# Performance work log

Hardware: AMD Instinct MI355X
Metric: run time of the kernel (lower is better)

## Reference

```python
"""Hybrid decoder trunk: parallel head groups (Hymba-style) of stick-breaking attention and differential attention.

Each layer is one pre-RMSNorm mixer sub-layer. A single combined input projection produces the
q/k/v/gate columns of both head groups. The stick-breaking group has no positional encoding. The
differential group uses partial rotary on the first quarter of each q/k head dim. Each group's
output is multiplied by its own SiLU gate path, the groups are concatenated and passed through one
output projection, then added to the residual. A per-layer input embedding p[i] is then projected to
D_MODEL, gated by a sigmoid of the normalised residual, and added. A final RMSNorm closes the trunk.

Inputs:  x (BATCH, SEQ, D_MODEL) f32, p (DEPTH, BATCH, SEQ, 256) f32, plus weights.
Output:  (BATCH, SEQ, D_MODEL).
"""
import math
import jax, jax.numpy as jnp
from jax import lax
import numpy as np

D_MODEL = 2048
BATCH = 8
SEQ = 2048
DEPTH = 1

D_MIX = D_MODEL
SB_HEADS = 8
SB_HEAD_DIM = 128
SB_WIDTH = SB_HEADS * SB_HEAD_DIM
DF_HEADS = 8
DF_QK_DIM = 64
DF_V_DIM = 2 * DF_QK_DIM
DF_WIDTH = DF_HEADS * DF_V_DIM
ROPE_DIM = DF_QK_DIM // 4
ROPE_THETA = 500000.0
PLE_DIM = 256
Q_BLOCK = 128
NORM_EPS = 1e-6
SUBLN_EPS = 1e-5
LAMBDA_STD = 0.1
IN_SIZES = (SB_WIDTH, SB_WIDTH, SB_WIDTH, SB_WIDTH,
            DF_HEADS * 2 * DF_QK_DIM, DF_HEADS * 2 * DF_QK_DIM,
            DF_WIDTH, DF_WIDTH)
IN_COLS = sum(IN_SIZES)


def rmsnorm(x, g, eps=NORM_EPS):
    xf = x.astype(jnp.float32)
    y = xf * lax.rsqrt(jnp.mean(xf * xf, axis=-1, keepdims=True) + eps)
    return (y * g.astype(jnp.float32)).astype(x.dtype)


def partial_rope(x, pos):
    half = ROPE_DIM // 2
    inv_freq = ROPE_THETA ** (-jnp.arange(0, ROPE_DIM, 2, dtype=jnp.float32) / ROPE_DIM)
    ang = pos.astype(jnp.float32)[:, None] * inv_freq[None, :]
    cos = jnp.cos(ang)[:, None, None, :].astype(x.dtype)
    sin = jnp.sin(ang)[:, None, None, :].astype(x.dtype)
    x1 = x[..., :half]
    x2 = x[..., half:ROPE_DIM]
    rot = jnp.concatenate([x1 * cos - x2 * sin, x2 * cos + x1 * sin], axis=-1)
    return jnp.concatenate([rot, x[..., ROPE_DIM:]], axis=-1)


def stick_breaking_attention(q, k, v):
    """q, k, v: (B, S, H, D). A[t,s] = beta_ts * prod_{s<j<t}(1-beta_tj), s<t only."""
    B, S, H, Dh = q.shape
    nb = S // Q_BLOCK
    scale = Dh ** -0.5
    kpos = jnp.arange(S)
    qb = q.reshape(B, nb, Q_BLOCK, H, Dh).transpose(1, 0, 2, 3, 4)

    def block(args):
        qi, bi = args
        z = jnp.einsum('bqhd,bkhd->bhqk', qi, k).astype(jnp.float32) * scale
        qpos = bi * Q_BLOCK + jnp.arange(Q_BLOCK)
        mask = kpos[None, :] < qpos[:, None]
        log_not_beta = jnp.where(mask, -jax.nn.softplus(z), 0.0)
        later = lax.cumsum(log_not_beta, axis=3, reverse=True) - log_not_beta
        w = jnp.where(mask, jnp.exp(jax.nn.log_sigmoid(z) + later), 0.0)
        return jnp.einsum('bhqk,bkhd->bqhd', w.astype(v.dtype), v)

    out = lax.map(block, (qb, jnp.arange(nb)))
    return out.transpose(1, 0, 2, 3, 4).reshape(B, S, H, Dh)


def differential_attention(q, k, v, lam):
    """q, k: (B, S, H, 2, dq); v: (B, S, H, dv). (softmax1 - lam*softmax2) @ v, causal."""
    B, S, H, _, dq = q.shape
    nb = S // Q_BLOCK
    scale = dq ** -0.5
    kpos = jnp.arange(S)
    qb = q.reshape(B, nb, Q_BLOCK, H, 2, dq).transpose(1, 0, 2, 3, 4, 5)

    def block(args):
        qi, bi = args
        s = jnp.einsum('bqhcd,bkhcd->bhcqk', qi, k).astype(jnp.float32) * scale
        qpos = bi * Q_BLOCK + jnp.arange(Q_BLOCK)
        mask = kpos[None, :] <= qpos[:, None]
        pr = jax.nn.softmax(jnp.where(mask, s, -jnp.inf), axis=-1)
        a = pr[:, :, 0] - lam * pr[:, :, 1]
        return jnp.einsum('bhqk,bkhd->bqhd', a.astype(v.dtype), v)

    out = lax.map(block, (qb, jnp.arange(nb)))
    return out.transpose(1, 0, 2, 3, 4).reshape(B, S, H, v.shape[-1])


def setup_inputs(seed: int = 0) -> dict:
    key = jax.random.key(seed)
    ks = jax.random.split(key, 16)
    f32 = jnp.float32
    nrm = lambda k, shape, scale: jax.random.normal(k, shape, f32) * scale
    return {
        "x": nrm(ks[0], (BATCH, SEQ, D_MODEL), 1.0),
        "p": nrm(ks[1], (DEPTH, BATCH, SEQ, PLE_DIM), 1.0),
        "norm_mix_g": 1.0 + nrm(ks[2], (DEPTH, D_MODEL), 0.02),
        "w_in": nrm(ks[3], (DEPTH, D_MODEL, IN_COLS), D_MODEL ** -0.5),
        "lambda_q1": nrm(ks[4], (DEPTH, DF_QK_DIM), LAMBDA_STD),
        "lambda_k1": nrm(ks[5], (DEPTH, DF_QK_DIM), LAMBDA_STD),
        "lambda_q2": nrm(ks[6], (DEPTH, DF_QK_DIM), LAMBDA_STD),
        "lambda_k2": nrm(ks[7], (DEPTH, DF_QK_DIM), LAMBDA_STD),
        "subln_g": 1.0 + nrm(ks[8], (DEPTH, DF_V_DIM), 0.02),
        "w_out": nrm(ks[9], (DEPTH, D_MIX, D_MODEL), D_MIX ** -0.5),
        "norm_ple_g": 1.0 + nrm(ks[10], (DEPTH, D_MODEL), 0.02),
        "w_ple_gate": nrm(ks[11], (DEPTH, D_MODEL, D_MODEL), D_MODEL ** -0.5),
        "w_ple_proj": nrm(ks[12], (DEPTH, PLE_DIM, D_MODEL), PLE_DIM ** -0.5),
        "norm_final_g": 1.0 + nrm(ks[13], (D_MODEL,), 0.02),
    }


def reference(x, p, norm_mix_g, w_in, lambda_q1, lambda_k1, lambda_q2, lambda_k2, subln_g,
              w_out, norm_ple_g, w_ple_gate, w_ple_proj, norm_final_g):
    B, S, _ = x.shape
    pos = jnp.arange(S)
    split_at = [int(v) for v in np.cumsum(IN_SIZES)[:-1]]
    h = x
    for i in range(DEPTH):
        lambda_init = 0.8 - 0.6 * math.exp(-0.3 * i)
        hn = rmsnorm(h, norm_mix_g[i])
        proj = hn @ w_in[i]
        sb_q, sb_k, sb_v, sb_g, df_q, df_k, df_v, df_g = jnp.split(proj, split_at, axis=-1)

        sb_shape = (B, S, SB_HEADS, SB_HEAD_DIM)
        sb_out = stick_breaking_attention(sb_q.reshape(sb_shape), sb_k.reshape(sb_shape),
                                          sb_v.reshape(sb_shape)).reshape(B, S, SB_WIDTH)

        qk_shape = (B, S, DF_HEADS, 2, DF_QK_DIM)
        dq = partial_rope(df_q.reshape(qk_shape), pos)
        dk = partial_rope(df_k.reshape(qk_shape), pos)
        lam = (jnp.exp(jnp.sum(lambda_q1[i] * lambda_k1[i]).astype(jnp.float32))
               - jnp.exp(jnp.sum(lambda_q2[i] * lambda_k2[i]).astype(jnp.float32))
               + lambda_init)
        df_out = differential_attention(dq, dk, df_v.reshape(B, S, DF_HEADS, DF_V_DIM), lam)
        df_out = rmsnorm(df_out, subln_g[i], SUBLN_EPS) * (1.0 - lambda_init)
        df_out = df_out.reshape(B, S, DF_WIDTH)

        mixed = jnp.concatenate([sb_out * jax.nn.silu(sb_g), df_out * jax.nn.silu(df_g)], axis=-1)
        h = h + mixed @ w_out[i]

        gate = jax.nn.sigmoid(rmsnorm(h, norm_ple_g[i]) @ w_ple_gate[i])
        h = h + gate * (p[i] @ w_ple_proj[i])
    return rmsnorm(h, norm_final_g)
```

## Files before the change

### kernel.hip

```cpp
#include <hip/hip_runtime.h>
#include <hip/hip_cooperative_groups.h>
#include <cstdio>
#include <cstdint>
namespace cg = cooperative_groups;
__device__ __forceinline__ int opaque_tid() { int t = (int)threadIdx.x; asm volatile("" : "+v"(t)); return t; }
#ifndef PROBE_DUP
#define PROBE_DUP 0
#endif
namespace pg8 {
#define PG8_LAS __attribute__((address_space(3)))
typedef unsigned short bf16_t;
typedef short bf16x8 __attribute__((ext_vector_type(8)));
typedef float f32x4 __attribute__((ext_vector_type(4)));
typedef unsigned u32x4 __attribute__((ext_vector_type(4)));
constexpr int BM = 256, BK = 64, HALF = 128, HTB = HALF * BK * 2  , STAGE_BYTES = 8 * HTB, NXCD = 8, WGM = 8;

__host__ __device__ __forceinline__ int lds_byte(int r, int c) { const int st = (r >> 4) * 2 + (c >> 5), rr = r & 15, cc = c & 31, ob = rr * 64 + cc * 2; return st * 1024 + (ob ^ (((ob >> 9) & 1) << 5)); }
__host__ __device__ __forceinline__ void stage_rc(int b, int& R, int& C) { const int st = b / 1024, sb = b % 1024, swz = sb ^ (((sb >> 9) & 1) << 5); R = (st >> 1) * 16 + swz / 64; C = (st & 1) * 32 + (swz % 64) / 2; }
__host__ __device__ __forceinline__ int perm32(int rho) { const int n = rho >> 4, i = rho & 15; return 8 * (i >> 2) + 4 * n + (i & 3); }

struct Unit { int pm, pn; };
struct Gemm { const bf16_t* A; const bf16_t* Bt; int M, N, K; };

struct StaticOrder {
// ... 70 lines not shown
            const bool last = (t == nt - 2);
            const char* a1 = cA + (size_t)(t + 1) * kstep;
            const char* a2 = last ? nA : cA + (size_t)(t + 2) * kstep; const char* b2 = last ? nB : cB + (size_t)(t + 2) * kstep;
            const char* a3 = a2 + kstep; const char* b3 = b2 + kstep;
            if (last && has_next) S.a_ready(nxt);
            if constexpr (SP2) {
            PG8_LDB(B0, 0, 0); PG8_LDB(B1, 0, 1); PG8_SCHED; PG8_LDA(At, 0, 0); PG8_STAGE(PG8_SA(1, 1), a1 + hstep, voffA);
            PG8_WAIT_V(8); PG8_WAIT_L(0); PG8_BAR; PG8_MMA(0, 0, At, B0); PG8_MMA(0, 1, At, B1); PG8_BAR; PG8_SCHED;
            PG8_LDA(At, 0, 1); PG8_STAGE(PG8_SB(0, 0), b2, voffB); PG8_STAGE(PG8_SB(0, 1), b2 + hstep, voffB); PG8_STAGE(PG8_SA(0, 0), a2, voffA);
            PG8_WAIT_V(8); PG8_WAIT_L(0); PG8_BAR; PG8_MMA(1, 0, At, B0); PG8_MMA(1, 1, At, B1); PG8_BAR; PG8_SCHED;
            PG8_LDB(B0, 1, 0); PG8_LDB(B1, 1, 1); PG8_SCHED; PG8_LDA(At, 1, 0); PG8_STAGE(PG8_SA(0, 1), a2 + hstep, voffA);
            PG8_WAIT_V(8); PG8_WAIT_L(0); PG8_BAR; PG8_MMA(0, 0, At, B0); PG8_MMA(0, 1, At, B1); PG8_BAR; PG8_SCHED;
            PG8_LDA(At, 1, 1); PG8_STAGE(PG8_SB(1, 0), b3, voffB); PG8_STAGE(PG8_SB(1, 1), b3 + hstep, voffB); PG8_STAGE(PG8_SA(1, 0), a3, voffA);
            PG8_WAIT_V(8); PG8_WAIT_L(0); PG8_BAR; PG8_MMA(1, 0, At, B0); PG8_MMA(1, 1, At, B1); PG8_BAR; PG8_SCHED;
            } else {
            PG8_LDB(B0, 0, 0); PG8_SCHED; PG8_LDA(At, 0, 0); PG8_STAGE(PG8_SA(1, 1), a1 + hstep, voffA);
            PG8_WAIT_L(8); PG8_BAR; PG8_WAIT_L(0); PG8_MMA(0, 0, At, B0); PG8_BAR; PG8_SCHED;
            PG8_LDB(B1, 0, 1); PG8_STAGE(PG8_SB(0, 0), b2, voffB);
            PG8_BAR; PG8_WAIT_L(0); PG8_MMA(0, 1, At, B1); PG8_BAR;
            PG8_LDA(At, 0, 1); PG8_STAGE(PG8_SA(0, 0), a2, voffA);
            PG8_BAR; PG8_WAIT_L(0); PG8_MMA(1, 0, At, B0); PG8_BAR; PG8_SCHED;
            PG8_STAGE(PG8_SB(0, 1), b2 + hstep, voffB);
            PG8_WAIT_V(6); PG8_BAR; PG8_MMA(1, 1, At, B1); PG8_BAR;
            PG8_LDB(B0, 1, 0); PG8_SCHED; PG8_LDA(At, 1, 0); PG8_STAGE(PG8_SA(0, 1), a2 + hstep, voffA);
            PG8_WAIT_L(8); PG8_BAR; PG8_WAIT_L(0); PG8_MMA(0, 0, At, B0); PG8_BAR; PG8_SCHED;
            PG8_LDB(B1, 1, 1); PG8_STAGE(PG8_SB(1, 0), b3, voffB);
            PG8_BAR; PG8_WAIT_L(0); PG8_MMA(0, 1, At, B1); PG8_BAR;
            PG8_LDA(At, 1, 1); PG8_STAGE(PG8_SA(1, 0), a3, voffA);
            PG8_BAR; PG8_WAIT_L(0); PG8_MMA(1, 0, At, B0); PG8_BAR; PG8_SCHED;
            PG8_STAGE(PG8_SB(1, 1), b3 + hstep, voffB);
            PG8_WAIT_V(6); PG8_BAR; PG8_MMA(1, 1, At, B1); PG8_BAR;
            }
        }
        if constexpr (ALIGN_EPI) { if (wr == 0) PG8_BAR; }
        if constexpr (!Epi::AFTER_DRAIN) { E(acc, cur, wr, wc, fr, fq); S.done(cur); }
        if (!has_next) break;
#pragma unroll
        for (int a = 0; a < 2; ++a)
#pragma unroll
            for (int b = 0; b < 2; ++b)
#pragma unroll
                for (int m = 0; m < 4; ++m)
#pragma unroll
                    for (int n = 0; n < 2; ++n) acc[a][b][m][n] = (f32x4){0.f, 0.f, 0.f, 0.f};
        cur = nxt; cA = nA; cB = nB; ++ui;
        if constexpr (ALIGN_EPI) { if (wr == 1) PG8_BAR; }
    }
    PG8_WAIT_V(0);
    if constexpr (!ALIGN_EPI) { if (wr == 0) PG8_BAR; }
    PG8_BAR;
    if constexpr (Epi::AFTER_DRAIN) { E.fused(acc, cur, wr, wc, fr, fq, lds, wid, lane); S.done(cur); }
#undef PG8_SA
#undef PG8_SB
#undef PG8_STAGE
#undef PG8_LDA
#undef PG8_LDB
#undef PG8_MMA
#undef PG8_WAIT_V
#undef PG8_WAIT_L
#undef PG8_BAR
#undef PG8_SCHED
}
}
#define LAS __attribute__((address_space(3)))
typedef unsigned short bf16_t;
typedef short bf16x8 __attribute__((ext_vector_type(8)));
typedef float f32x4 __attribute__((ext_vector_type(4)));
typedef float f32x2 __attribute__((ext_vector_type(2)));
typedef float f32x16 __attribute__((ext_vector_type(16)));
typedef unsigned u32x4 __attribute__((ext_vector_type(4)));
typedef unsigned u32x2 __attribute__((ext_vector_type(2)));

constexpr int NTOK = 16384, DM = 2048, SEQ = 2048, NBATCH = 8, PLE = 256;
constexpr int NPROJ = 6144;
constexpr int PQ_SB = 0, PK_SB = 1024, PG_SB = 2048, PQ_DF = 3072, PK_DF = 4096, PG_DF = 5120;
constexpr float LOG2E = 1.4426950408889634f;
constexpr float SBQ_SCALE = 0.08838834764831845f * LOG2E;
constexpr float DFQ_SCALE = 0.125f * LOG2E;
constexpr float NORM_EPS = 1e-6f, SUBLN_EPS = 1e-5f;
constexpr float LAMBDA_INIT = 0.2f;

constexpr size_t MiB = 1u << 20;
constexpr size_t WS_CTL = 0;
constexpr size_t CTL_SS2 = 0, CTL_SS3 = 65536, CTL_LAM = 131072, CTL_ROPE = 262144;
constexpr size_t WS_WIN = 2 * MiB, WS_WOUT = 34 * MiB, WS_WGATE = 42 * MiB, WS_WPROJ = 50 * MiB, WS_PB = 52 * MiB;
constexpr size_t WS_XN = 64 * MiB, WS_MIXED = 64 * MiB;
constexpr size_t WS_PROJ = 128 * MiB, WS_VT = 320 * MiB, WS_KIMG = 384 * MiB, WS_END = 448 * MiB;
constexpr size_t WS_HB = 128 * MiB, WS_PLE = 192 * MiB;
constexpr size_t WS_H2B = 64 * MiB;

constexpr int LDS_BYTES = 131072 + 1024;

__device__ __forceinline__ unsigned cvt_pk(float lo, float hi) { unsigned r; asm volatile("v_cvt_pk_bf16_f32 %0, %1, %2" : "=v"(r) : "v"(lo), "v"(hi)); return r; }
__device__ __forceinline__ float bf_lo(unsigned w) { return __uint_as_float(w << 16); }
__device__ __forceinline__ float bf_hi(unsigned w) { return __uint_as_float(w & 0xffff0000u); }
__device__ __forceinline__ float wave_sum(float v) {
#pragma unroll
    for (int o = 1; o < 64; o <<= 1) v += __shfl_xor(v, o);
    return v;
}
__device__ __forceinline__ float fast_exp2(float x) { return __builtin_amdgcn_exp2f(x); }
__device__ __forceinline__ float fast_log2(float x) { return __builtin_amdgcn_logf(x); }
__device__ __forceinline__ float silu_f(float x) { return x * __builtin_amdgcn_rcpf(1.f + fast_exp2(-x * LOG2E)); }
__device__ __forceinline__ float sigmoid_f(float x) { return __builtin_amdgcn_rcpf(1.f + fast_exp2(-x * LOG2E)); }

namespace pg8 {
struct EpiBf16 {
    static constexpr bool PERM = true, AFTER_DRAIN = false;
    bf16_t* O; int ldc;
    __device__ __forceinline__ void operator()(const f32x4 (&acc)[2][2][4][2], const Unit& u, int wr, int wc, int fr, int fq) const {
        const int row0 = u.pm * BM + wr * 64 + fr; const int col0 = u.pn * BM + wc * 32 + 8 * fq;
#pragma unroll
        for (int ai = 0; ai < 2; ++ai)
#pragma unroll
            for (int m = 0; m < 4; ++m) { bf16_t* rowp = O + (size_t)(row0 + ai * HALF + m * 16) * ldc + col0;
#pragma unroll
                for (int bj = 0; bj < 2; ++bj) { const f32x4 v0 = acc[ai][bj][m][0], v1 = acc[ai][bj][m][1];
                    u32x4 w; w.x = cvt_pk_bf16(v0[0], v0[1]); w.y = cvt_pk_bf16(v0[2], v0[3]); w.z = cvt_pk_bf16(v1[0], v1[1]); w.w = cvt_pk_bf16(v1[2], v1[3]);
                    *(u32x4*)(rowp + bj * HALF) = w; } }
    }
};
struct EpiProj {
    static constexpr bool PERM = true, AFTER_DRAIN = false;
    bf16_t* O; const float* rope; bf16_t* KI;
    __device__ __forceinline__ void operator()(const f32x4 (&acc)[2][2][4][2], const Unit& u, int wr, int wc, int fr, int fq) const {
        const int row0 = u.pm * BM + wr * 64 + fr; const int col0 = u.pn * BM + wc * 32 + 8 * fq;
        const int kind = u.pn >> 2;
        const bool dorope = (kind == 3 || kind == 4) && ((wc & 1) == 0) && (fq < 2);
        const float sc = kind == 0 ? SBQ_SCALE : (kind == 3 ? DFQ_SCALE : 1.f);
        const bool dosilu = (kind == 2 || kind == 5);
#pragma unroll
        for (int ai = 0; ai < 2; ++ai)
#pragma unroll
            for (int m = 0; m < 4; ++m) { const int row = row0 + ai * HALF + m * 16; bf16_t* rowp = O + (size_t)row * NPROJ + col0;
                if (kind == 1 || kind == 4) {
                    const int cw = col0 & 1023; rowp = KI + ((size_t)(((kind == 4 ? 8 : 0) + (row >> 11)) * 8 + (cw >> 7)) * SEQ + (row & (SEQ - 1))) * 128 + (cw & 127); }
                f32x4 cs0 = {1.f, 0.f, 1.f, 0.f}, cs1 = {1.f, 0.f, 1.f, 0.f};
                if (dorope) { const f32x4* rp = (const f32x4*)(rope + ((size_t)(row & (SEQ - 1)) * 8 + 4 * fq) * 2); cs0 = rp[0]; cs1 = rp[1]; }
#pragma unroll
                for (int bj = 0; bj < 2; ++bj) { f32x4 v0 = acc[ai][bj][m][0], v1 = acc[ai][bj][m][1];
                    if (dorope) {
                        f32x4 a, b;
                        a[0] = v0[0] * cs0[0] - v0[1] * cs0[1]; a[1] = v0[1] * cs0[0] + v0[0] * cs0[1];
                        a[2] = v0[2] * cs0[2] - v0[3] * cs0[3]; a[3] = v0[3] * cs0[2] + v0[2] * cs0[3];
                        b[0] = v1[0] * cs1[0] - v1[1] * cs1[1]; b[1] = v1[1] * cs1[0] + v1[0] * cs1[1];
                        b[2] = v1[2] * cs1[2] - v1[3] * cs1[3]; b[3] = v1[3] * cs1[2] + v1[2] * cs1[3];
                        v0 = a; v1 = b; }
                    if (dosilu) {
#pragma unroll
                        for (int j = 0; j < 4; ++j) { v0[j] = silu_f(v0[j]); v1[j] = silu_f(v1[j]); } }
                    v0 = v0 * sc; v1 = v1 * sc;
                    u32x4 w; w.x = cvt_pk_bf16(v0[0], v0[1]); w.y = cvt_pk_bf16(v0[2], v0[3]); w.z = cvt_pk_bf16(v1[0], v1[1]); w.w = cvt_pk_bf16(v1[2], v1[3]);
                    *(u32x4*)(rowp + ((kind == 1 || kind == 4) ? bj * SEQ * 128 : bj * HALF)) = w; } }
    }
};
struct EpiVt {
    static constexpr bool PERM = true, AFTER_DRAIN = false;
    bf16_t* O;
    __device__ __forceinline__ void operator()(const f32x4 (&acc)[2][2][4][2], const Unit& u, int wr, int wc, int fr, int fq) const {
        const int row0 = u.pm * BM + wr * 64 + fr; const int col0 = u.pn * BM + wc * 32 + 8 * fq;
        const int p0 = (fq & 1) ? 4 : 0, p1 = (fq & 1) ? 12 : 8;
#pragma unroll
        for (int ai = 0; ai < 2; ++ai)
#pragma unroll
            for (int m = 0; m < 4; ++m) { const int row = row0 + ai * HALF + m * 16; const int gh = row >> 7, d = row & 127;
#pragma unroll
                for (int bj = 0; bj < 2; ++bj) { const int col = col0 + bj * HALF; const int b = col >> 11, sq = col & (SEQ - 1);
// ... 198 lines not shown
                    for (int d = 0; d < 4; ++d)
#pragma unroll
                        for (int i = 0; i < 16; ++i) o[d][i] *= alpha;
                }
            }
            if (MODE == 1) {
                __builtin_amdgcn_sched_barrier(0);
#pragma unroll
                for (int d = 2; d < 4; ++d)
#pragma unroll
                    for (int kb = 0; kb < 2; ++kb)
#pragma unroll
                        for (int sp = 0; sp < 2; ++sp) vf[d][kb][sp] = *(const LAS bf16x8*)(lds + bo + vfrag + d * 32 * VP + (32 * kb + 16 * sp) * 2);
                __builtin_amdgcn_sched_barrier(0);
            }
#pragma unroll
            for (int d = 0; d < 4; ++d)
#pragma unroll
                for (int kb = 0; kb < 2; ++kb)
#pragma unroll
                    for (int sp = 0; sp < 2; ++sp) {
                        const bf16x8 a = (MODE == 1) ? vf[d][kb][sp] : *(const LAS bf16x8*)(lds + bo + vfrag + d * 32 * VP + (32 * kb + 16 * sp) * 2);
                        o[d] = __builtin_amdgcn_mfma_f32_32x32x16_bf16(a, pf[kb][sp], o[d], 0, 0, 0);
                    }
        }
        if (t > 0) ATT_STORE((cur ^ 1) * BUF_BYTES);
        if (MODE == 0) { if (lane == 0) flags[(it & 1) * 8 + wid] = wdone ? 1 : 0; }
        __syncthreads();
        if (t == 0) break;
        if (MODE == 0) { int alld = 1;
#pragma unroll
            for (int w2 = 0; w2 < 8; ++w2) alld &= flags[(it & 1) * 8 + w2];
            if (alld) break; }
        cur ^= 1;
    }
#undef ATT_LOAD
#undef ATT_STORE
    const size_t tok = tokbase + tq;
    if (MODE == 0) {
        const bf16_t* gp = PROJ + tok * NPROJ + PG_SB + hh * 128 + 4 * h;
        bf16_t* op = MIXED + tok * DM + hh * 128 + 4 * h;
#pragma unroll
        for (int d = 0; d < 4; ++d)
#pragma unroll
            for (int g = 0; g < 4; ++g) { const u32x2 gw = *(const u32x2*)(gp + 32 * d + 8 * g);
                u32x2 ow; ow.x = cvt_pk(o[d][4 * g] * bf_lo(gw.x), o[d][4 * g + 1] * bf_hi(gw.x)); ow.y = cvt_pk(o[d][4 * g + 2] * bf_lo(gw.y), o[d][4 * g + 3] * bf_hi(gw.y));
                *(u32x2*)(op + 32 * d + 8 * g) = ow; }
    } else {
        const float lt = l_run + __shfl_xor(l_run, 32);
        const float inv = 1.f / lt;
        LAS float* xq = (LAS float*)lds + (qg * 32 + r) * XP + 4 * h;
        if (role == 1) {
            const float f = inv * lam;
#pragma unroll
            for (int d = 0; d < 4; ++d)
#pragma unroll
                for (int g = 0; g < 4; ++g) *(LAS f32x4*)(xq + 32 * d + 8 * g) = (f32x4){o[d][4 * g] * f, o[d][4 * g + 1] * f, o[d][4 * g + 2] * f, o[d][4 * g + 3] * f};
        }
        __syncthreads();
        if (role == 0) {
            float q = 0.f;
#pragma unroll
            for (int d = 0; d < 4; ++d)
#pragma unroll
                for (int g = 0; g < 4; ++g) { const f32x4 x2 = *(const LAS f32x4*)(xq + 32 * d + 8 * g);
#pragma unroll
                    for (int j = 0; j < 4; ++j) { const float v = o[d][4 * g + j] * inv - x2[j]; o[d][4 * g + j] = v; q += v * v; } }
            q += __shfl_xor(q, 32);
            const float rs = rsqrtf(q * (1.f / 128.f) + SUBLN_EPS) * (1.f - LAMBDA_INIT);
            const bf16_t* gp = PROJ + tok * NPROJ + PG_DF + hh * 128 + 4 * h;
            bf16_t* op = MIXED + tok * DM + 1024 + hh * 128 + 4 * h;
            const float* sg = subln_g + 4 * h;
#pragma unroll
            for (int d = 0; d < 4; ++d)
#pragma unroll
                for (int g = 0; g < 4; ++g) { const u32x2 gw = *(const u32x2*)(gp + 32 * d + 8 * g); const f32x4 sv = *(const f32x4*)(sg + 32 * d + 8 * g);
                    u32x2 ow; ow.x = cvt_pk(o[d][4 * g] * rs * sv[0] * bf_lo(gw.x), o[d][4 * g + 1] * rs * sv[1] * bf_hi(gw.x));
                    ow.y = cvt_pk(o[d][4 * g + 2] * rs * sv[2] * bf_lo(gw.y), o[d][4 * g + 3] * rs * sv[3] * bf_hi(gw.y));
                    *(u32x2*)(op + 32 * d + 8 * g) = ow; }
        }
    }
}
}
__device__ __forceinline__ int win_dst_row(int c) {
    const int seg = c >> 10, w = c & 1023, d6 = w & 63;
    const int wp = d6 < 16 ? (w & ~63) + (d6 < 8 ? 2 * d6 : 2 * (d6 - 8) + 1) : w;
    switch (seg) { case 0: return w; case 1: return 1024 + w; case 2: return 6144 + w; case 3: return 2048 + w;
                   case 4: return 3072 + wp; case 5: return 4096 + wp; case 6: return 7168 + w; default: return 5120 + w; }
}
template <bool WIN>
__device__ __forceinline__ void p0_transpose_item(const float* __restrict__ W, int K, int N, bf16_t* __restrict__ WT, const float* __restrict__ kscale, LAS float* scr, int item, int lane) {
    const int nblk = N / 32, kb = item / nblk, nb = item % nblk, k0 = 64 * kb, n0 = 32 * nb;
#pragma unroll
    for (int i = 0; i < 32; ++i) { const int kk = 2 * i + (lane >> 5); float v = W[(size_t)(k0 + kk) * N + n0 + (lane & 31)]; if (kscale) v *= kscale[k0 + kk]; scr[kk * 33 + (lane & 31)] = v; }
    asm volatile("s_waitcnt lgkmcnt(0)" ::: "memory");
    const int c = lane & 7;
#pragma unroll
    for (int j = 0; j < 4; ++j) { const int n = (lane >> 3) + 8 * j; const LAS float* s = scr + (8 * c) * 33 + n;
        u32x4 o; o.x = cvt_pk(s[0 * 33], s[1 * 33]); o.y = cvt_pk(s[2 * 33], s[3 * 33]); o.z = cvt_pk(s[4 * 33], s[5 * 33]); o.w = cvt_pk(s[6 * 33], s[7 * 33]);
        const int dn = WIN ? win_dst_row(n0 + n) : (n0 + n);
        *(u32x4*)(WT + (size_t)dn * K + k0 + 8 * c) = o; }
    asm volatile("s_waitcnt lgkmcnt(0)" ::: "memory");
}
__device__ __forceinline__ void rms_row_to_bf16(const float* __restrict__ xrow, const float* __restrict__ g, bf16_t* __restrict__ orow, int lane) {
    const f32x4* xr = (const f32x4*)xrow + lane; f32x4 v[8]; float s = 0.f;
#pragma unroll
    for (int j = 0; j < 8; ++j) { v[j] = xr[64 * j]; s += (v[j][0] * v[j][0] + v[j][1] * v[j][1]) + (v[j][2] * v[j][2] + v[j][3] * v[j][3]); }
    const float rstd = rsqrtf(wave_sum(s) * (1.f / DM) + NORM_EPS);
    const f32x4* gr = (const f32x4*)g + lane; u32x2* o8 = (u32x2*)orow + lane;
#pragma unroll
    for (int j = 0; j < 8; ++j) { const f32x4 gv = gr[64 * j]; u32x2 w; w.x = cvt_pk(v[j][0] * rstd * gv[0], v[j][1] * rstd * gv[1]); w.y = cvt_pk(v[j][2] * rstd * gv[2], v[j][3] * rstd * gv[3]); o8[64 * j] = w; }
}

struct Args { const float* in[14]; float* out; unsigned char* ws; };

__global__ void __launch_bounds__(512, 2) fwd_megakernel(Args a) {
    extern __shared__ __attribute__((aligned(16))) unsigned char lds_raw[];
    LAS unsigned char* lds = (LAS unsigned char*)lds_raw;
    cg::grid_group grid = cg::this_grid();
    const int tid = threadIdx.x, lane = tid & 63, wave = __builtin_amdgcn_readfirstlane(tid >> 6);
    const int G = gridDim.x, bx = blockIdx.x;
    const int vcu = (G % 8 == 0) ? (bx % 8) * (G / 8) + bx / 8 : bx;
    unsigned char* ws = a.ws;
    float* ss2 = (float*)(ws + WS_CTL + CTL_SS2); float* ss3 = (float*)(ws + WS_CTL + CTL_SS3); float* lamp = (float*)(ws + WS_CTL + CTL_LAM); float* rope = (float*)(ws + WS_CTL + CTL_ROPE);
    bf16_t* WIN = (bf16_t*)(ws + WS_WIN); bf16_t* WOUT = (bf16_t*)(ws + WS_WOUT); bf16_t* WGATE = (bf16_t*)(ws + WS_WGATE); bf16_t* WPROJ = (bf16_t*)(ws + WS_WPROJ);
    bf16_t* PB = (bf16_t*)(ws + WS_PB); bf16_t* XN = (bf16_t*)(ws + WS_XN); bf16_t* MIXED = (bf16_t*)(ws + WS_MIXED); bf16_t* PROJ = (bf16_t*)(ws + WS_PROJ);
    bf16_t* VT = (bf16_t*)(ws + WS_VT); bf16_t* KIMG = (bf16_t*)(ws + WS_KIMG); bf16_t* HB = (bf16_t*)(ws + WS_HB); bf16_t* PLEB = (bf16_t*)(ws + WS_PLE); bf16_t* H2B = (bf16_t*)(ws + WS_H2B);
    const float* x = a.in[0]; float* out = a.out;

    for (int rep_ = 0; rep_ < ((PROBE_DUP & 1) ? 2 : 1); ++rep_) {
        if (rep_) __syncthreads();
        const int gw = bx * 8 + wave, NGW = G * 8; const int gt = bx * 512 + tid, NGT = G * 512;
        for (int i = gt; i < 2 * NTOK; i += NGT) ss2[i] = 0.f;
        if (gt == 0) { float s1 = 0.f, s2 = 0.f; for (int i = 0; i < 64; ++i) { s1 += a.in[4][i] * a.in[5][i]; s2 += a.in[6][i] * a.in[7][i]; } lamp[0] = expf(s1) - expf(s2) + LAMBDA_INIT; }
        for (int i = gt; i < SEQ * 8; i += NGT) { const int pos = i >> 3, f = i & 7;
            const float invf = (float)exp2(-(double)f * 0.125 * 18.931568569324174);
            const float angf = (float)pos * invf;
            const double tw = 6.283185307179586476925; double ang = (double)angf; ang -= tw * rint(ang / tw);
            rope[2 * i] = (float)cos(ang); rope[2 * i + 1] = (float)sin(ang); }
        LAS float* scr = (LAS float*)(lds + wave * 16384);
        constexpr int I_IN = (DM / 64) * (8192 / 32), I_SQ = (DM / 64) * (DM / 32), I_PR = (PLE / 64) * (DM / 32);
        for (int it = gw; it < I_IN + 2 * I_SQ + I_PR; it += NGW) {
            int rr = it;
            if (rr < I_IN) { p0_transpose_item<true>(a.in[3], DM, 8192, WIN, nullptr, scr, rr, lane); continue; } rr -= I_IN;
            if (rr < I_SQ) { p0_transpose_item<false>(a.in[9], DM, DM, WOUT, nullptr, scr, rr, lane); continue; } rr -= I_SQ;
            if (rr < I_SQ) { p0_transpose_item<false>(a.in[11], DM, DM, WGATE, a.in[10], scr, rr, lane); continue; } rr -= I_SQ;
            p0_transpose_item<false>(a.in[12], PLE, DM, WPROJ, nullptr, scr, rr, lane);
        }
        for (int m = gw; m < NTOK; m += NGW) rms_row_to_bf16(x + (size_t)m * DM, a.in[2], XN + (size_t)m * DM, lane);
        for (int i = gt; i < NTOK * PLE / 8; i += NGT) { const f32x4 v0 = ((const f32x4*)a.in[1])[2 * i], v1 = ((const f32x4*)a.in[1])[2 * i + 1];
            u32x4 w; w.x = cvt_pk(v0[0], v0[1]); w.y = cvt_pk(v0[2], v0[3]); w.z = cvt_pk(v1[0], v1[1]); w.w = cvt_pk(v1[2], v1[3]); ((u32x4*)PB)[i] = w; }
    }
    grid.sync();
    for (int rep_ = 0; rep_ < ((PROBE_DUP & 2) ? 2 : 1); ++rep_) {
        if (rep_) __syncthreads();
        { pg8::Gemm g{XN, WIN, NTOK, NPROJ, DM}; pg8::StaticOrder S; S.init(NTOK, NPROJ, G, bx); pg8::EpiProj E{PROJ, rope, KIMG};
          pg8::gemm_phase<pg8::EpiProj, pg8::StaticOrder, true, true>(lds, g, S, E); }
        __syncthreads();
        { pg8::Gemm g{WIN + (size_t)NPROJ * DM, XN, 2048, NTOK, DM}; pg8::StaticOrder S; S.init(2048, NTOK, G, bx); pg8::EpiVt E{VT};
          pg8::gemm_phase<pg8::EpiVt, pg8::StaticOrder, true, true>(lds, g, S, E); }
    }
    grid.sync();
    for (int rep_ = 0; rep_ < ((PROBE_DUP & 4) ? 2 : 1); ++rep_) {
        const float lam = lamp[0];
        for (int su = vcu; su < 256; su += G) {
            const int grp = su >> 4, j = su & 15;
#pragma unroll 1
            for (int k = 0; k < 4; ++k) { const int bh = 4 * grp + k; const int qb = (k & 1) ? 15 - j : j;
                att::attn_unit<1>(lds, PROJ, KIMG, VT, MIXED, bh >> 3, bh & 7, qb, lam, a.in[8]); }
        }
#pragma unroll 1
        for (int u = vcu; u < 512; u += G) att::attn_unit<0>(lds, PROJ, KIMG, VT, MIXED, (u >> 3) >> 3, (u >> 3) & 7, u & 7, lam, a.in[8]);
    }
    grid.sync();
    {
        __syncthreads();
        { pg8::Gemm g{MIXED, WOUT, NTOK, DM, DM}; pg8::StaticOrder S; S.init(NTOK, DM, G, bx); pg8::EpiRes E{x, HB, ss2};
          pg8::gemm_phase<pg8::EpiRes, pg8::StaticOrder, true, true>(lds, g, S, E); }
        __syncthreads();
        { pg8::Gemm g{PB, WPROJ, NTOK, DM, PLE}; pg8::StaticOrder S; S.init(NTOK, DM, G, bx); pg8::EpiBf16 E{PLEB, DM};
          pg8::gemm_phase<pg8::EpiBf16, pg8::StaticOrder, true, true>(lds, g, S, E); }
    }
    grid.sync();
    {
        pg8::Gemm g{HB, WGATE, NTOK, DM, DM}; pg8::StaticOrder S; S.init(NTOK, DM, G, bx); pg8::EpiGate E{HB, H2B, PLEB, ss2, ss3};
        pg8::gemm_phase<pg8::EpiGate, pg8::StaticOrder, true, true>(lds, g, S, E);
    }
    grid.sync();
    {
        const int tid5 = opaque_tid(), lane = tid5 & 63, wave = __builtin_amdgcn_readfirstlane(tid5 >> 6);
        const int gw = bx * 8 + wave, NGW = G * 8; const f32x4* gr = (const f32x4*)a.in[13];
        for (int m = gw; m < NTOK; m += NGW) { const float rstd = rsqrtf(ss3[m] * (1.f / DM) + NORM_EPS); f32x4* orow = (f32x4*)(out + (size_t)m * DM); const u32x4* hrow = (const u32x4*)(H2B + (size_t)m * DM);
#pragma unroll
            for (int j = 0; j < 4; ++j) { const int c = lane + 64 * j; const u32x4 hw = hrow[c]; const f32x4 g0 = gr[2 * c], g1 = gr[2 * c + 1];
                orow[2 * c] = (f32x4){bf_lo(hw.x) * rstd * g0[0], bf_hi(hw.x) * rstd * g0[1], bf_lo(hw.y) * rstd * g0[2], bf_hi(hw.y) * rstd * g0[3]};
                orow[2 * c + 1] = (f32x4){bf_lo(hw.z) * rstd * g1[0], bf_hi(hw.z) * rstd * g1[1], bf_lo(hw.w) * rstd * g1[2], bf_hi(hw.w) * rstd * g1[3]}; } }
    }
}

extern "C" void kernel_launch(void* const* d_in, const int* in_sizes, int n_in, void* d_out, int out_size, void* d_ws, size_t ws_size, hipStream_t stream) {
    static int grid = 0;
    if (grid == 0) {
        if (n_in != 14 || out_size != NTOK * DM || ws_size < WS_END) { fprintf(stderr, "kernel_launch: unexpected shapes (n_in %d out %d ws %zu)\n", n_in, out_size, ws_size); grid = -1; return; }
        int dev = 0, cus = 0, per_cu = 0;
        (void)hipGetDevice(&dev); (void)hipDeviceGetAttribute(&cus, hipDeviceAttributeMultiprocessorCount, dev);
        (void)hipFuncSetAttribute((const void*)fwd_megakernel, hipFuncAttributeMaxDynamicSharedMemorySize, LDS_BYTES);
        (void)hipOccupancyMaxActiveBlocksPerMultiprocessor(&per_cu, (const void*)fwd_megakernel, 512, LDS_BYTES);
        if (per_cu < 1) { fprintf(stderr, "kernel_launch: occupancy query says %d blocks/CU\n", per_cu); per_cu = 1; }
        grid = cus * per_cu;
    }
    if (grid < 0) return;
    Args a{};
    for (int i = 0; i < 14; ++i) a.in[i] = (const float*)d_in[i];
    a.out = (float*)d_out; a.ws = (unsigned char*)d_ws;
    void* args[] = {&a};
    hipError_t e = hipLaunchCooperativeKernel((void*)fwd_megakernel, dim3(grid), dim3(512), args, LDS_BYTES, stream);
    if (e != hipSuccess) fprintf(stderr, "cooperative launch failed: %s (grid %d)\n", hipGetErrorString(e), grid);
}
```

Measured before the change: 1.290 ms.

## Replace grid.sync with hierarchical per-XCD barrier and software-pipeline phase-0 loads

Replaces four cooperative-groups grid syncs with a custom two-level barrier. Blocks first arrive at a per-XCD counter, then one representative per XCD joins a top-level counter, so fewer atomics contend on one global location. The barrier has a spin timeout and needs a memset of its control words before each launch. Phase 0 weight transposes and the input RMSNorm rows are software-pipelined: the next item's global loads are issued while the current item is written, and the k-scale multiply moves to the store side. This aims to cut barrier latency and hide load latency, at the cost of a hand-rolled barrier with subtle memory-ordering risks, an extra memset call and more registers.

```diff
diff --git a/kernel.hip b/kernel.hip
--- a/kernel.hip
+++ b/kernel.hip
@@ -176,7 +176,7 @@
 
 constexpr size_t MiB = 1u << 20;
 constexpr size_t WS_CTL = 0;
-constexpr size_t CTL_SS2 = 0, CTL_SS3 = 65536, CTL_LAM = 131072, CTL_ROPE = 262144;
+constexpr size_t CTL_SS2 = 0, CTL_SS3 = 65536, CTL_LAM = 131072, CTL_ROPE = 262144, CTL_BAR = 524288, CTL_BAR_BYTES = 16384;
 constexpr size_t WS_WIN = 2 * MiB, WS_WOUT = 34 * MiB, WS_WGATE = 42 * MiB, WS_WPROJ = 50 * MiB, WS_PB = 52 * MiB;
 constexpr size_t WS_XN = 64 * MiB, WS_MIXED = 64 * MiB;
 constexpr size_t WS_PROJ = 128 * MiB, WS_VT = 320 * MiB, WS_KIMG = 384 * MiB, WS_END = 448 * MiB;
@@ -541,34 +541,113 @@
     }
 }
 }
+#define XB_TMO      128
+#define XB_XCNT(j)  (256  + 64 * (j))
+#define XB_XSUB(j)  (1280 + 64 * (j))
+#define XB_XGEN(j)  (2304 + 64 * (j))
+#define XB_TOP      3328
+#define XB_TOPGEN   3392
+#define XCD_BAR_WORDS 3456
+#define XB_SPIN_CAP (1u << 18)
+
+__device__ __forceinline__ unsigned xb_ld(unsigned* p)              { return __hip_atomic_load(p, __ATOMIC_RELAXED, __HIP_MEMORY_SCOPE_AGENT); }
+__device__ __forceinline__ unsigned xb_add(unsigned* p, unsigned v) { return __hip_atomic_fetch_add(p, v, __ATOMIC_RELAXED, __HIP_MEMORY_SCOPE_AGENT); }
+__device__ __forceinline__ unsigned xb_xcc_id() { return (unsigned)__builtin_amdgcn_s_getreg((3 << 11) | 20) & 0xFu; }
+#define XB_SPIN(cond, bar) do { unsigned _sp = 0; while (cond) { __builtin_amdgcn_s_sleep(1); \
+    if ((++_sp & 255u) == 0u) { if (xb_ld(&(bar)[XB_TMO])) break; if (_sp > XB_SPIN_CAP) { atomicAdd(&(bar)[XB_TMO], 1u); break; } } } } while (0)
+
+struct XcdBarrier {
+    unsigned* bar; unsigned x;
+    volatile LAS unsigned* st;
+};
+
+__device__ __forceinline__ XcdBarrier xcd_barrier_post(unsigned* bar, volatile LAS unsigned* st) {
+    XcdBarrier b; b.bar = bar; b.x = xb_xcc_id(); b.st = st;
+    if (threadIdx.x == 0) (void)xb_add(&bar[XB_XCNT(b.x)], 1u);
+    return b;
+}
+__device__ __forceinline__ void xcd_barrier_complete(unsigned* bar, unsigned x, unsigned& nloc, unsigned& nx) {
+    const unsigned G = gridDim.x * gridDim.y * gridDim.z;
+    unsigned sum, cnt, mine, sp = 0u;
+    for (;;) {
+        sum = 0u; cnt = 0u; mine = 0u;
+#pragma unroll
+        for (unsigned j = 0; j < 16; ++j) { const unsigned c = xb_ld(&bar[XB_XCNT(j)]); sum += c; cnt += (c > 0u) ? 1u : 0u; mine = (j == x) ? c : mine; }
+        if (sum == G) break;
+        __builtin_amdgcn_s_sleep(1);
+        if ((++sp & 255u) == 0u) { if (xb_ld(&bar[XB_TMO])) break; if (sp > XB_SPIN_CAP) { atomicAdd(&bar[XB_TMO], 1u); break; } }
+    }
+    nloc = mine > 0u ? mine : 1u; nx = cnt > 0u ? cnt : 1u;
+}
+
+__device__ __forceinline__ void xcd_barrier(const XcdBarrier& b) {
+    asm volatile("s_waitcnt vmcnt(0)" ::: "memory");
+    __syncthreads();
+    if (threadIdx.x == 0) {
+        unsigned* bar = b.bar;
+        __builtin_amdgcn_s_waitcnt(0);
+        unsigned nloc = b.st[0], nx = b.st[1];
+        if (nloc == 0u) { xcd_barrier_complete(bar, b.x, nloc, nx); b.st[0] = nloc; b.st[1] = nx; }
+        const unsigned old = xb_add(&bar[XB_XSUB(b.x)], 1u);
+        const unsigned gen = old / nloc;
+        if (old + 1u == (gen + 1u) * nloc) {
+            __builtin_amdgcn_fence(__ATOMIC_RELEASE, "agent");
+            asm volatile("s_waitcnt vmcnt(0)" ::: "memory");
+            const unsigned og = xb_add(&bar[XB_TOP], 1u);
+            const unsigned tg = og / nx;
+            if (og + 1u == (tg + 1u) * nx) xb_add(&bar[XB_TOPGEN], 1u);
+            else XB_SPIN(xb_ld(&bar[XB_TOPGEN]) == tg, bar);
+            __builtin_amdgcn_fence(__ATOMIC_ACQUIRE, "agent");
+            xb_add(&bar[XB_XGEN(b.x)], 1u);
+            asm volatile("s_waitcnt vmcnt(0)" ::: "memory");
+        } else {
+            XB_SPIN(xb_ld(&bar[XB_XGEN(b.x)]) == gen, bar);
+            __builtin_amdgcn_fence(__ATOMIC_ACQUIRE, "agent");
+            asm volatile("s_waitcnt vmcnt(0)" ::: "memory");
+        }
+    }
+    __syncthreads();
+}
+
 __device__ __forceinline__ int win_dst_row(int c) {
     const int seg = c >> 10, w = c & 1023, d6 = w & 63;
     const int wp = d6 < 16 ? (w & ~63) + (d6 < 8 ? 2 * d6 : 2 * (d6 - 8) + 1) : w;
     switch (seg) { case 0: return w; case 1: return 1024 + w; case 2: return 6144 + w; case 3: return 2048 + w;
                    case 4: return 3072 + wp; case 5: return 4096 + wp; case 6: return 7168 + w; default: return 5120 + w; }
 }
-template <bool WIN>
-__device__ __forceinline__ void p0_transpose_item(const float* __restrict__ W, int K, int N, bf16_t* __restrict__ WT, const float* __restrict__ kscale, LAS float* scr, int item, int lane) {
-    const int nblk = N / 32, kb = item / nblk, nb = item % nblk, k0 = 64 * kb, n0 = 32 * nb;
-#pragma unroll
-    for (int i = 0; i < 32; ++i) { const int kk = 2 * i + (lane >> 5); float v = W[(size_t)(k0 + kk) * N + n0 + (lane & 31)]; if (kscale) v *= kscale[k0 + kk]; scr[kk * 33 + (lane & 31)] = v; }
-    asm volatile("s_waitcnt lgkmcnt(0)" ::: "memory");
-    const int c = lane & 7;
+struct TItem { const float* W; bf16_t* WT; const float* ks; int K, N, win, item; };
+__device__ __forceinline__ void tr_load(const TItem& t, float (&v)[32], int lane) {
+    const int nblk = t.N / 32, kb = t.item / nblk, nb = t.item % nblk; const float* p = t.W + (size_t)(64 * kb + (lane >> 5)) * t.N + 32 * nb + (lane & 31);
+#pragma unroll
+    for (int i = 0; i < 32; ++i) v[i] = p[(size_t)(2 * i) * t.N];
+}
+__device__ __forceinline__ void tr_write(const float (&v)[32], LAS float* scr, int lane) {
+#pragma unroll
+    for (int i = 0; i < 32; ++i) scr[(2 * i + (lane >> 5)) * 33 + (lane & 31)] = v[i];
+}
+__device__ __forceinline__ void tr_store(const TItem& t, LAS float* scr, int lane) {
+    const int nblk = t.N / 32, kb = t.item / nblk, nb = t.item % nblk, k0 = 64 * kb, n0 = 32 * nb, c = lane & 7;
+    f32x4 s0 = {1.f, 1.f, 1.f, 1.f}, s1 = {1.f, 1.f, 1.f, 1.f};
+    if (t.ks) { s0 = *(const f32x4*)(t.ks + k0 + 8 * c); s1 = *(const f32x4*)(t.ks + k0 + 8 * c + 4); }
 #pragma unroll
     for (int j = 0; j < 4; ++j) { const int n = (lane >> 3) + 8 * j; const LAS float* s = scr + (8 * c) * 33 + n;
-        u32x4 o; o.x = cvt_pk(s[0 * 33], s[1 * 33]); o.y = cvt_pk(s[2 * 33], s[3 * 33]); o.z = cvt_pk(s[4 * 33], s[5 * 33]); o.w = cvt_pk(s[6 * 33], s[7 * 33]);
-        const int dn = WIN ? win_dst_row(n0 + n) : (n0 + n);
-        *(u32x4*)(WT + (size_t)dn * K + k0 + 8 * c) = o; }
-    asm volatile("s_waitcnt lgkmcnt(0)" ::: "memory");
-}
-__device__ __forceinline__ void rms_row_to_bf16(const float* __restrict__ xrow, const float* __restrict__ g, bf16_t* __restrict__ orow, int lane) {
-    const f32x4* xr = (const f32x4*)xrow + lane; f32x4 v[8]; float s = 0.f;
-#pragma unroll
-    for (int j = 0; j < 8; ++j) { v[j] = xr[64 * j]; s += (v[j][0] * v[j][0] + v[j][1] * v[j][1]) + (v[j][2] * v[j][2] + v[j][3] * v[j][3]); }
+        u32x4 o; o.x = cvt_pk(s[0 * 33] * s0[0], s[1 * 33] * s0[1]); o.y = cvt_pk(s[2 * 33] * s0[2], s[3 * 33] * s0[3]); o.z = cvt_pk(s[4 * 33] * s1[0], s[5 * 33] * s1[1]); o.w = cvt_pk(s[6 * 33] * s1[2], s[7 * 33] * s1[3]);
+        const int dn = t.win ? win_dst_row(n0 + n) : (n0 + n);
+        *(u32x4*)(t.WT + (size_t)dn * t.K + k0 + 8 * c) = o; }
+}
+__device__ __forceinline__ void rms_load(const float* __restrict__ xrow, f32x4 (&v)[8], int lane) {
+    const f32x4* xr = (const f32x4*)xrow + lane;
+#pragma unroll
+    for (int j = 0; j < 8; ++j) v[j] = xr[64 * j];
+}
+__device__ __forceinline__ void rms_finish(const f32x4 (&v)[8], const f32x4 (&gv)[8], bf16_t* __restrict__ orow, int lane) {
+    float s = 0.f;
+#pragma unroll
+    for (int j = 0; j < 8; ++j) s += (v[j][0] * v[j][0] + v[j][1] * v[j][1]) + (v[j][2] * v[j][2] + v[j][3] * v[j][3]);
     const float rstd = rsqrtf(wave_sum(s) * (1.f / DM) + NORM_EPS);
-    const f32x4* gr = (const f32x4*)g + lane; u32x2* o8 = (u32x2*)orow + lane;
-#pragma unroll
-    for (int j = 0; j < 8; ++j) { const f32x4 gv = gr[64 * j]; u32x2 w; w.x = cvt_pk(v[j][0] * rstd * gv[0], v[j][1] * rstd * gv[1]); w.y = cvt_pk(v[j][2] * rstd * gv[2], v[j][3] * rstd * gv[3]); o8[64 * j] = w; }
+    u32x2* o8 = (u32x2*)orow + lane;
+#pragma unroll
+    for (int j = 0; j < 8; ++j) { u32x2 w; w.x = cvt_pk(v[j][0] * rstd * gv[j][0], v[j][1] * rstd * gv[j][1]); w.y = cvt_pk(v[j][2] * rstd * gv[j][2], v[j][3] * rstd * gv[j][3]); o8[64 * j] = w; }
 }
 
 struct Args { const float* in[14]; float* out; unsigned char* ws; };
@@ -586,6 +665,10 @@
     bf16_t* PB = (bf16_t*)(ws + WS_PB); bf16_t* XN = (bf16_t*)(ws + WS_XN); bf16_t* MIXED = (bf16_t*)(ws + WS_MIXED); bf16_t* PROJ = (bf16_t*)(ws + WS_PROJ);
     bf16_t* VT = (bf16_t*)(ws + WS_VT); bf16_t* KIMG = (bf16_t*)(ws + WS_KIMG); bf16_t* HB = (bf16_t*)(ws + WS_HB); bf16_t* PLEB = (bf16_t*)(ws + WS_PLE); bf16_t* H2B = (bf16_t*)(ws + WS_H2B);
     const float* x = a.in[0]; float* out = a.out;
+    volatile LAS unsigned* xst = (volatile LAS unsigned*)(lds + 131072);
+    if (tid == 0) { xst[0] = 0u; xst[1] = 0u; }
+    __syncthreads();
+    const XcdBarrier xb = xcd_barrier_post((unsigned*)(ws + WS_CTL + CTL_BAR), xst);
 
     for (int rep_ = 0; rep_ < ((PROBE_DUP & 1) ? 2 : 1); ++rep_) {
         if (rep_) __syncthreads();
@@ -598,15 +681,41 @@
             const double tw = 6.283185307179586476925; double ang = (double)angf; ang -= tw * rint(ang / tw);
             rope[2 * i] = (float)cos(ang); rope[2 * i + 1] = (float)sin(ang); }
         LAS float* scr = (LAS float*)(lds + wave * 16384);
-        constexpr int I_IN = (DM / 64) * (8192 / 32), I_SQ = (DM / 64) * (DM / 32), I_PR = (PLE / 64) * (DM / 32);
-        for (int it = gw; it < I_IN + 2 * I_SQ + I_PR; it += NGW) {
-            int rr = it;
-            if (rr < I_IN) { p0_transpose_item<true>(a.in[3], DM, 8192, WIN, nullptr, scr, rr, lane); continue; } rr -= I_IN;
-            if (rr < I_SQ) { p0_transpose_item<false>(a.in[9], DM, DM, WOUT, nullptr, scr, rr, lane); continue; } rr -= I_SQ;
-            if (rr < I_SQ) { p0_transpose_item<false>(a.in[11], DM, DM, WGATE, a.in[10], scr, rr, lane); continue; } rr -= I_SQ;
-            p0_transpose_item<false>(a.in[12], PLE, DM, WPROJ, nullptr, scr, rr, lane);
+        constexpr int I_IN = (DM / 64) * (8192 / 32), I_SQ = (DM / 64) * (DM / 32), I_PR = (PLE / 64) * (DM / 32), I_ALL = I_IN + 2 * I_SQ + I_PR;
+#define P0_DECODE(T, it_) do { int rr_ = (it_); \
+            if (rr_ < I_IN) { T = TItem{a.in[3], WIN, nullptr, DM, 8192, 1, rr_}; } \
+            else if (rr_ < I_IN + I_SQ) { T = TItem{a.in[9], WOUT, nullptr, DM, DM, 0, rr_ - I_IN}; } \
+            else if (rr_ < I_IN + 2 * I_SQ) { T = TItem{a.in[11], WGATE, a.in[10], DM, DM, 0, rr_ - I_IN - I_SQ}; } \
+            else { T = TItem{a.in[12], WPROJ, nullptr, PLE, DM, 0, rr_ - I_IN - 2 * I_SQ}; } } while (0)
+        {
+            float tv[32]; TItem cur, nxt; int it = gw;
+            if (it < I_ALL) { P0_DECODE(cur, it); tr_load(cur, tv, lane); }
+            while (it < I_ALL) {
+                tr_write(tv, scr, lane);
+                const int itn = it + NGW;
+                if (itn < I_ALL) { P0_DECODE(nxt, itn); tr_load(nxt, tv, lane); }
+                asm volatile("s_waitcnt lgkmcnt(0)" ::: "memory");
+                tr_store(cur, scr, lane);
+                asm volatile("s_waitcnt lgkmcnt(0)" ::: "memory");
+                cur = nxt; it = itn;
+            }
         }
-        for (int m = gw; m < NTOK; m += NGW) rms_row_to_bf16(x + (size_t)m * DM, a.in[2], XN + (size_t)m * DM, lane);
+#undef P0_DECODE
+        {
+            f32x4 gv[8], va[8], vb[8];
+            { const f32x4* gr = (const f32x4*)a.in[2] + lane;
+#pragma unroll
+              for (int j = 0; j < 8; ++j) gv[j] = gr[64 * j]; }
+            int m = gw;
+            if (m < NTOK) rms_load(x + (size_t)m * DM, va, lane);
+            for (; m < NTOK; m += 2 * NGW) {
+                const int m1 = m + NGW, m2 = m + 2 * NGW;
+                if (m1 < NTOK) rms_load(x + (size_t)m1 * DM, vb, lane);
+                rms_finish(va, gv, XN + (size_t)m * DM, lane);
+                if (m2 < NTOK) rms_load(x + (size_t)m2 * DM, va, lane);
+                if (m1 < NTOK) rms_finish(vb, gv, XN + (size_t)m1 * DM, lane);
+            }
+        }
         for (int i = gt; i < NTOK * PLE / 8; i += NGT) { const f32x4 v0 = ((const f32x4*)a.in[1])[2 * i], v1 = ((const f32x4*)a.in[1])[2 * i + 1];
             u32x4 w; w.x = cvt_pk(v0[0], v0[1]); w.y = cvt_pk(v0[2], v0[3]); w.z = cvt_pk(v1[0], v1[1]); w.w = cvt_pk(v1[2], v1[3]); ((u32x4*)PB)[i] = w; }
     }
@@ -619,7 +728,7 @@
         { pg8::Gemm g{WIN + (size_t)NPROJ * DM, XN, 2048, NTOK, DM}; pg8::StaticOrder S; S.init(2048, NTOK, G, bx); pg8::EpiVt E{VT};
           pg8::gemm_phase<pg8::EpiVt, pg8::StaticOrder, true, true>(lds, g, S, E); }
     }
-    grid.sync();
+    xcd_barrier(xb);
     for (int rep_ = 0; rep_ < ((PROBE_DUP & 4) ? 2 : 1); ++rep_) {
         const float lam = lamp[0];
         for (int su = vcu; su < 256; su += G) {
@@ -631,7 +740,7 @@
 #pragma unroll 1
         for (int u = vcu; u < 512; u += G) att::attn_unit<0>(lds, PROJ, KIMG, VT, MIXED, (u >> 3) >> 3, (u >> 3) & 7, u & 7, lam, a.in[8]);
     }
-    grid.sync();
+    xcd_barrier(xb);
     {
         __syncthreads();
         { pg8::Gemm g{MIXED, WOUT, NTOK, DM, DM}; pg8::StaticOrder S; S.init(NTOK, DM, G, bx); pg8::EpiRes E{x, HB, ss2};
@@ -640,12 +749,12 @@
         { pg8::Gemm g{PB, WPROJ, NTOK, DM, PLE}; pg8::StaticOrder S; S.init(NTOK, DM, G, bx); pg8::EpiBf16 E{PLEB, DM};
           pg8::gemm_phase<pg8::EpiBf16, pg8::StaticOrder, true, true>(lds, g, S, E); }
     }
-    grid.sync();
+    xcd_barrier(xb);
     {
         pg8::Gemm g{HB, WGATE, NTOK, DM, DM}; pg8::StaticOrder S; S.init(NTOK, DM, G, bx); pg8::EpiGate E{HB, H2B, PLEB, ss2, ss3};
         pg8::gemm_phase<pg8::EpiGate, pg8::StaticOrder, true, true>(lds, g, S, E);
     }
-    grid.sync();
+    xcd_barrier(xb);
     {
         const int tid5 = opaque_tid(), lane = tid5 & 63, wave = __builtin_amdgcn_readfirstlane(tid5 >> 6);
         const int gw = bx * 8 + wave, NGW = G * 8; const f32x4* gr = (const f32x4*)a.in[13];
@@ -672,6 +781,7 @@
     Args a{};
     for (int i = 0; i < 14; ++i) a.in[i] = (const float*)d_in[i];
     a.out = (float*)d_out; a.ws = (unsigned char*)d_ws;
+    (void)hipMemsetAsync((unsigned char*)d_ws + WS_CTL + CTL_BAR, 0, CTL_BAR_BYTES, stream);
     void* args[] = {&a};
     hipError_t e = hipLaunchCooperativeKernel((void*)fwd_megakernel, dim3(grid), dim3(512), args, LDS_BYTES, stream);
     if (e != hipSuccess) fprintf(stderr, "cooperative launch failed: %s (grid %d)\n", hipGetErrorString(e), grid);
```

Result: faster. 1.186 ms (-8.0%).
